# Optimization experiments

Measured on AMD Instinct MI355X. Metric: run time of the kernel, lower is better.

The kernel has to match this reference:

```python
import jax, jax.numpy as jnp
from jax import lax
import numpy as np

D_MODEL = 1024
BATCH = 16
SEQ = 4096
DEPTH = 1
DEC_BATCH = 8
DEC_SEQ = 64
PAST_LEN = 2048

CHUNK = 64
Q_BLOCK = 128
N_MEM = 256
FOX_HEADS = 8
FOX_HEAD_DIM = 64
FOX_WIDTH = FOX_HEADS * FOX_HEAD_DIM
MLA_HEADS = 8
MLA_NOPE_DIM = 64
MLA_ROPE_DIM = 32
MLA_V_DIM = 64
MLA_WIDTH = MLA_HEADS * MLA_V_DIM
MLA_Q_RANK = 384
MLA_KV_RANK = 256
MIX_WIDTH = FOX_WIDTH + MLA_WIDTH
MEM_HEADS = 4
MEM_HEAD_DIM = 128
MEM_WIDTH = MEM_HEADS * MEM_HEAD_DIM
D_FF = -(-8 * D_MODEL // (3 * 256)) * 256
ROPE_THETA = 10000.0
RMS_EPS = 1e-6
FORGET_BIAS_INIT = 3.0
FOX_SCALE = FOX_HEAD_DIM ** -0.5
MLA_SCALE = (MLA_NOPE_DIM + MLA_ROPE_DIM) ** -0.5
MEM_SCALE = MEM_HEAD_DIM ** -0.5
IN_SPLITS = (FOX_WIDTH, FOX_WIDTH, FOX_WIDTH, FOX_HEADS, MLA_Q_RANK, MLA_KV_RANK, MLA_ROPE_DIM)
IN_WIDTH = 3 * FOX_WIDTH + FOX_HEADS + MLA_Q_RANK + MLA_KV_RANK + MLA_ROPE_DIM


def rms_norm(x, g):
    xf = x.astype(jnp.float32)
    y = xf * lax.rsqrt(jnp.mean(xf * xf, axis=-1, keepdims=True) + RMS_EPS)
    return (y * g.astype(jnp.float32)).astype(x.dtype)


def rope_tables(pos):
    half = MLA_ROPE_DIM // 2
    inv = ROPE_THETA ** (-jnp.arange(half, dtype=jnp.float32) / half)
    ang = pos.astype(jnp.float32)[:, None] * inv[None, :]
    return jnp.cos(ang), jnp.sin(ang)


def apply_rope(x, cos, sin):
    xf = x.astype(jnp.float32)
    x1, x2 = jnp.split(xf, 2, axis=-1)
    return jnp.concatenate([x1 * cos - x2 * sin, x2 * cos + x1 * sin], axis=-1).astype(x.dtype)


def attend(q, k, v, q_pos, k_pos, scale, unit, q_bias=None, k_bias=None):
    s = jnp.einsum("bqhd,bkhd->bhqk", q, k).astype(jnp.float32) * scale
    if q_bias is not None:
        s = s + jnp.swapaxes(q_bias, 1, 2)[..., :, None] - jnp.swapaxes(k_bias, 1, 2)[..., None, :]
    visible = (k_pos[None, :] // unit) <= (q_pos[:, None] // unit)
    s = jnp.where(visible, s, -jnp.inf)
    p = jax.nn.softmax(s, axis=-1).astype(v.dtype)
    return jnp.einsum("bhqk,bkhd->bqhd", p, v)


def attend_blocks(q, k, v, q_pos, k_pos, scale, unit, q_bias=None, k_bias=None):
    B, T, H, dk = q.shape
    nb = T // Q_BLOCK
    qb = jnp.swapaxes(q.reshape(B, nb, Q_BLOCK, H, dk), 0, 1)
    pb = q_pos.reshape(nb, Q_BLOCK)
    if q_bias is None:
        out = lax.map(lambda a: attend(a[0], k, v, a[1], k_pos, scale, unit), (qb, pb))
    else:
        bb = jnp.swapaxes(q_bias.reshape(B, nb, Q_BLOCK, H), 0, 1)
        out = lax.map(lambda a: attend(a[0], k, v, a[1], k_pos, scale, unit, a[2], k_bias), (qb, pb, bb))
    return jnp.swapaxes(out, 0, 1).reshape(B, T, H, v.shape[-1])


def project_mixers(h, pos, w_in, b_f, g_cq, w_uq, g_ckv):
    B, T, _ = h.shape
    z = h @ w_in
    offs = np.cumsum(IN_SPLITS)[:-1].tolist()
    q_f, k_f, v_f, f_logit, c_q, c_kv, k_r = jnp.split(z, offs, axis=-1)
    fox_q = q_f.reshape(B, T, FOX_HEADS, FOX_HEAD_DIM)
    fox_k = k_f.reshape(B, T, FOX_HEADS, FOX_HEAD_DIM)
    fox_v = v_f.reshape(B, T, FOX_HEADS, FOX_HEAD_DIM)
    logf = jax.nn.log_sigmoid((f_logit + b_f).astype(jnp.float32))
    cos, sin = rope_tables(pos)
    q_m = (rms_norm(c_q, g_cq) @ w_uq).reshape(B, T, MLA_HEADS, MLA_NOPE_DIM + MLA_ROPE_DIM)
    q_nope, q_rope = jnp.split(q_m, [MLA_NOPE_DIM], axis=-1)
    mla_q = jnp.concatenate([q_nope, apply_rope(q_rope, cos[:, None, :], sin[:, None, :])], axis=-1)
    ckv = rms_norm(c_kv, g_ckv)
    kr = apply_rope(k_r, cos, sin)
    return fox_q, fox_k, fox_v, logf, mla_q, ckv, kr


def mla_keys_values(ckv, kr, w_ukv):
    B, S, _ = ckv.shape
    kv = (ckv @ w_ukv).reshape(B, S, MLA_HEADS, MLA_NOPE_DIM + MLA_V_DIM)
    k_nope, v = jnp.split(kv, [MLA_NOPE_DIM], axis=-1)
    k = jnp.concatenate([k_nope, jnp.broadcast_to(kr[:, :, None, :], (B, S, MLA_HEADS, MLA_ROPE_DIM))], axis=-1)
    return k, v


def memory_kv(mem, g_mem_src, w_mk, w_mv):
    B, M, _ = mem.shape
    m = rms_norm(mem, g_mem_src)
    return ((m @ w_mk).reshape(B, M, MEM_HEADS, MEM_HEAD_DIM),
            (m @ w_mv).reshape(B, M, MEM_HEADS, MEM_HEAD_DIM))


def trunk_layer(x, pos, mem_k, mem_v, past, w):
    (g_mix, w_in, b_f, g_cq, w_uq, g_ckv, w_ukv, g_fox_out, g_mla_out, w_o,
     g_mem, w_mq, w_mo, g_ffn, w_gate, w_up, w_down) = w
    B, T, _ = x.shape
    h = rms_norm(x, g_mix)
    fox_q, fox_k, fox_v, logf, mla_q, ckv, kr = project_mixers(h, pos, w_in, b_f, g_cq, w_uq, g_ckv)
    if past is None:
        cum = jnp.cumsum(logf, axis=1)
        fox_o = attend_blocks(fox_q, fox_k, fox_v, pos, pos, FOX_SCALE, 1, cum, cum)
        mk, mv = mla_keys_values(ckv, kr, w_ukv)
        mla_o = attend_blocks(mla_q, mk, mv, pos, pos, MLA_SCALE, CHUNK)
    else:
        c_fk, c_fv, c_lf, c_ckv, c_kr = past
        P = c_fk.shape[1]
        k_pos = jnp.arange(P + T, dtype=jnp.int32)
        cum = jnp.cumsum(jnp.concatenate([c_lf.astype(jnp.float32), logf], axis=1), axis=1)
        fox_o = attend(fox_q, jnp.concatenate([c_fk, fox_k], axis=1), jnp.concatenate([c_fv, fox_v], axis=1),
                       pos, k_pos, FOX_SCALE, 1, cum[:, P:], cum)
        mk, mv = mla_keys_values(jnp.concatenate([c_ckv, ckv], axis=1), jnp.concatenate([c_kr, kr], axis=1), w_ukv)
        mla_o = attend(mla_q, mk, mv, pos, k_pos, MLA_SCALE, CHUNK)
    mixed = jnp.concatenate([rms_norm(fox_o.reshape(B, T, FOX_WIDTH), g_fox_out),
                             rms_norm(mla_o.reshape(B, T, MLA_WIDTH), g_mla_out)], axis=-1)
    x = x + mixed @ w_o
    q = (rms_norm(x, g_mem) @ w_mq).reshape(B, T, MEM_HEADS, MEM_HEAD_DIM)
    s = jnp.einsum("bqhd,bmhd->bhqm", q, mem_k).astype(jnp.float32) * MEM_SCALE
    p = jax.nn.softmax(s, axis=-1).astype(mem_v.dtype)
    o = jnp.einsum("bhqm,bmhd->bqhd", p, mem_v).reshape(B, T, MEM_WIDTH)
    x = x + o @ w_mo
    hf = rms_norm(x, g_ffn)
    x = x + (jax.nn.silu(hf @ w_gate) * (hf @ w_up)) @ w_down
    return x, (fox_k, fox_v, logf, ckv, kr)


def setup_inputs(seed: int = 0) -> dict:
    key = jax.random.key(seed)
    ks = iter(jax.random.split(key, 40))
    f32 = jnp.float32

    def nrm(shape, scale=1.0):
        return jax.random.normal(next(ks), shape, f32) * scale

    def gain(n):
        return 1.0 + nrm((DEPTH, n), 0.02)

    L = DEPTH
    return {
        "x_prompt": nrm((BATCH, SEQ, D_MODEL)),
        "x_sample": nrm((DEC_BATCH, DEC_SEQ, D_MODEL)),
        "mem_prompt": nrm((BATCH, N_MEM, D_MODEL)),
        "cache_fox_k": nrm((L, DEC_BATCH, PAST_LEN, FOX_HEADS, FOX_HEAD_DIM)),
        "cache_fox_v": nrm((L, DEC_BATCH, PAST_LEN, FOX_HEADS, FOX_HEAD_DIM)),
        "cache_fox_logf": jax.nn.log_sigmoid(FORGET_BIAS_INIT + nrm((L, DEC_BATCH, PAST_LEN, FOX_HEADS))),
        "cache_mla_ckv": nrm((L, DEC_BATCH, PAST_LEN, MLA_KV_RANK)),
        "cache_mla_kr": nrm((L, DEC_BATCH, PAST_LEN, MLA_ROPE_DIM)),
        "cache_mem_k": nrm((L, DEC_BATCH, N_MEM, MEM_HEADS, MEM_HEAD_DIM)),
        "cache_mem_v": nrm((L, DEC_BATCH, N_MEM, MEM_HEADS, MEM_HEAD_DIM)),
        "g_mix": gain(D_MODEL),
        "w_in": nrm((L, D_MODEL, IN_WIDTH), D_MODEL ** -0.5),
        "b_f": FORGET_BIAS_INIT + nrm((L, FOX_HEADS), 0.1),
        "g_cq": gain(MLA_Q_RANK),
        "w_uq": nrm((L, MLA_Q_RANK, MLA_HEADS * (MLA_NOPE_DIM + MLA_ROPE_DIM)), MLA_Q_RANK ** -0.5),
        "g_ckv": gain(MLA_KV_RANK),
        "w_ukv": nrm((L, MLA_KV_RANK, MLA_HEADS * (MLA_NOPE_DIM + MLA_V_DIM)), MLA_KV_RANK ** -0.5),
        "g_fox_out": gain(FOX_WIDTH),
        "g_mla_out": gain(MLA_WIDTH),
        "w_o": nrm((L, MIX_WIDTH, D_MODEL), MIX_WIDTH ** -0.5),
        "g_mem_src": gain(D_MODEL),
        "w_mk": nrm((L, D_MODEL, MEM_WIDTH), D_MODEL ** -0.5),
        "w_mv": nrm((L, D_MODEL, MEM_WIDTH), D_MODEL ** -0.5),
        "g_mem": gain(D_MODEL),
        "w_mq": nrm((L, D_MODEL, MEM_WIDTH), D_MODEL ** -0.5),
        "w_mo": nrm((L, MEM_WIDTH, D_MODEL), MEM_WIDTH ** -0.5),
        "g_ffn": gain(D_MODEL),
        "w_gate": nrm((L, D_MODEL, D_FF), D_MODEL ** -0.5),
        "w_up": nrm((L, D_MODEL, D_FF), D_MODEL ** -0.5),
        "w_down": nrm((L, D_FF, D_MODEL), D_FF ** -0.5),
        "g_final": 1.0 + nrm((D_MODEL,), 0.02),
    }


def reference(x_prompt, x_sample, mem_prompt, cache_fox_k, cache_fox_v, cache_fox_logf,
              cache_mla_ckv, cache_mla_kr, cache_mem_k, cache_mem_v,
              g_mix, w_in, b_f, g_cq, w_uq, g_ckv, w_ukv, g_fox_out, g_mla_out, w_o,
              g_mem_src, w_mk, w_mv, g_mem, w_mq, w_mo, g_ffn, w_gate, w_up, w_down, g_final):
    t_p = x_prompt.shape[1]
    t_s = x_sample.shape[1]
    past_len = cache_fox_k.shape[2]
    pos_p = jnp.arange(t_p, dtype=jnp.int32)
    pos_s = past_len + jnp.arange(t_s, dtype=jnp.int32)
    xp, xs = x_prompt, x_sample
    rows_p, rows_s, mem_p = [], [], []
    for l in range(DEPTH):
        w = (g_mix[l], w_in[l], b_f[l], g_cq[l], w_uq[l], g_ckv[l], w_ukv[l], g_fox_out[l], g_mla_out[l], w_o[l],
             g_mem[l], w_mq[l], w_mo[l], g_ffn[l], w_gate[l], w_up[l], w_down[l])
        mk_p, mv_p = memory_kv(mem_prompt, g_mem_src[l], w_mk[l], w_mv[l])
        xp, rp = trunk_layer(xp, pos_p, mk_p, mv_p, None, w)
        past = (cache_fox_k[l], cache_fox_v[l], cache_fox_logf[l], cache_mla_ckv[l], cache_mla_kr[l])
        xs, rs = trunk_layer(xs, pos_s, cache_mem_k[l], cache_mem_v[l], past, w)
        rows_p.append(rp)
        rows_s.append(rs)
        mem_p.append((mk_p, mv_p))
    y_prompt = rms_norm(xp, g_final)
    y_sample = rms_norm(xs, g_final)
    p_fox_k = jnp.stack([r[0] for r in rows_p])
    p_fox_v = jnp.stack([r[1] for r in rows_p])
    p_fox_logf = jnp.stack([r[2] for r in rows_p])
    p_mla_ckv = jnp.stack([r[3] for r in rows_p])
    p_mla_kr = jnp.stack([r[4] for r in rows_p])
    p_mem_k = jnp.stack([m[0] for m in mem_p])
    p_mem_v = jnp.stack([m[1] for m in mem_p])
    s_fox_k = jnp.stack([r[0] for r in rows_s])
    s_fox_v = jnp.stack([r[1] for r in rows_s])
    s_fox_logf = jnp.stack([r[2] for r in rows_s])
    s_mla_ckv = jnp.stack([r[3] for r in rows_s])
    s_mla_kr = jnp.stack([r[4] for r in rows_s])
    return (y_prompt, y_sample, p_fox_k, p_fox_v, p_fox_logf, p_mla_ckv, p_mla_kr, p_mem_k, p_mem_v,
            s_fox_k, s_fox_v, s_fox_logf, s_mla_ckv, s_mla_kr)
```

## Files before the change

### kernel.hip

```cpp
#include <hip/hip_runtime.h>
#include <hip/hip_cooperative_groups.h>
#include <cstdio>
#include <cstdint>
namespace cg = cooperative_groups;
namespace pg8 {
#define PG8_LAS __attribute__((address_space(3)))
typedef unsigned short bf16_t;
typedef short bf16x8 __attribute__((ext_vector_type(8)));
typedef float f32x4 __attribute__((ext_vector_type(4)));
typedef unsigned u32x4 __attribute__((ext_vector_type(4)));
constexpr int BM = 256, BK = 64, HALF = 128, HTB = HALF * BK * 2  , STAGE_BYTES = 8 * HTB, NXCD = 8, WGM = 8;

__host__ __device__ __forceinline__ int lds_byte(int r, int c) { const int st = (r >> 4) * 2 + (c >> 5), rr = r & 15, cc = c & 31, ob = rr * 64 + cc * 2; return st * 1024 + (ob ^ (((ob >> 9) & 1) << 5)); }
__host__ __device__ __forceinline__ void stage_rc(int b, int& R, int& C) { const int st = b / 1024, sb = b % 1024, swz = sb ^ (((sb >> 9) & 1) << 5); R = (st >> 1) * 16 + swz / 64; C = (st & 1) * 32 + (swz % 64) / 2; }
__host__ __device__ __forceinline__ int perm32(int rho) { const int n = rho >> 4, i = rho & 15; return 8 * (i >> 2) + 4 * n + (i & 3); }

struct Unit { int pm, pn; };
struct Gemm { const bf16_t* A; const bf16_t* Bt; int M, N, K; };

struct StaticOrder {
    int nM, nN, nwg, G, c;
    __host__ __device__ void init(int M, int N, int G_, int c_) { nM = M / BM; nN = N / BM; nwg = nM * nN; G = G_; c = c_; }
    __host__ __device__ bool next(int i, Unit& u) const {
        const long L = (long)i * G + c; if (L >= nwg) return false;
// ... 311 lines not shown
    }
    if (MODE == 1) {
        const int pos = (wact ? qpw : d.qpos0) + r32; const float* cp = d.ROPE + pos * 16 + hi * 8;
        const f32x4 c0 = *(const f32x4*)cp, c1 = *(const f32x4*)(cp + 4), s0 = *(const f32x4*)(cp + 65536), s1 = *(const f32x4*)(cp + 65540);
        const u32x4 a = __builtin_bit_cast(u32x4, qf[4]), b = __builtin_bit_cast(u32x4, qf[5]); u32x4 oa, ob;
#pragma unroll
        for (int k = 0; k < 4; ++k) {
            const float x1l = __uint_as_float(a[k] << 16), x1h = __uint_as_float(a[k] & 0xffff0000u), x2l = __uint_as_float(b[k] << 16), x2h = __uint_as_float(b[k] & 0xffff0000u);
            const float cl = (k < 2) ? c0[2 * k] : c1[2 * k - 4], ch = (k < 2) ? c0[2 * k + 1] : c1[2 * k - 3], sl = (k < 2) ? s0[2 * k] : s1[2 * k - 4], sh = (k < 2) ? s0[2 * k + 1] : s1[2 * k - 3];
            oa[k] = pk2(x1l * cl - x2l * sl, x1h * ch - x2h * sh); ob[k] = pk2(x2l * cl + x1l * sl, x2h * ch + x1h * sh);
        }
        qf[4] = __builtin_bit_cast(bf16x8, oa); qf[5] = __builtin_bit_cast(bf16x8, ob);
    }
    float cq = 0.f;
    if (MODE == 0) cq = d.CK[(size_t)((wact ? qpw : d.qpos0) + r32) * 8];
    u32x4 kreg[NKC], vreg[NVC], k2reg = (u32x4){0u, 0u, 0u, 0u}; float ckreg = 0.f;
#define ATT_LOAD(t) do { \
        _Pragma("unroll") for (int i_ = 0; i_ < NKC; ++i_) { const int id_ = tid + 512 * i_, row_ = id_ / CPRK, c_ = id_ % CPRK; \
            kreg[i_] = *(const u32x4*)(d.K + (size_t)((t) * 64 + row_) * d.ldk + c_ * 8); } \
        _Pragma("unroll") for (int i_ = 0; i_ < NVC; ++i_) { const int id_ = tid + 512 * i_, row_ = id_ / CPRV, c_ = id_ % CPRV; \
            vreg[i_] = *(const u32x4*)(d.V + (size_t)((t) * 64 + row_) * d.ldv + c_ * 8); } \
        if (MODE == 1) { if (tid < 256) k2reg = *(const u32x4*)(d.K2 + (size_t)((t) * 64 + (tid >> 2)) * 32 + (tid & 3) * 8); } \
        if (MODE == 0) { if (tid < 64) ckreg = d.CK[(size_t)((t) * 64 + tid) * 8]; } } while (0)
#define ATT_STORE(buf) do { \
        _Pragma("unroll") for (int i_ = 0; i_ < NKC; ++i_) { const int id_ = tid + 512 * i_, row_ = id_ / CPRK, c_ = id_ % CPRK; \
            *(LAS u32x4*)(lds + KB0 + (buf) * KBS + row_ * KS + c_ * 16) = kreg[i_]; } \
        _Pragma("unroll") for (int i_ = 0; i_ < NVC; ++i_) { const int id_ = tid + 512 * i_, row_ = id_ / CPRV, c_ = id_ % CPRV; \
            *(LAS u32x4*)(lds + VB0 + (buf) * VBS + ((row_ >> 3) * VSUB + (c_ >> 2)) * 512 + (row_ & 7) * 64 + (c_ & 3) * 16) = vreg[i_]; } \
        if (MODE == 1) { if (tid < 256) *(LAS u32x4*)(lds + KB0 + (buf) * KBS + (tid >> 2) * KS + 128 + (tid & 3) * 16) = k2reg; } \
        if (MODE == 0) { if (tid < 64) *(LAS float*)(lds + CKO + (buf) * 256 + tid * 4) = ckreg; } } while (0)
    f32x16 o[VSUB];
#pragma unroll
    for (int db = 0; db < VSUB; ++db)
#pragma unroll
        for (int i = 0; i < 16; ++i) o[db][i] = 0.f;
    float mrun = -1e30f, lrun = 0.f;
    ATT_LOAD(0); ATT_STORE(0); __syncthreads();
    for (int t = 0; t < NT; ++t) {
        const int buf = t & 1;
        if (t + 1 < NT) ATT_LOAD(t + 1);
        if (t <= tmax) {
            f32x16 s[2];
#pragma unroll
            for (int sb = 0; sb < 2; ++sb) {
                f32x16 c;
#pragma unroll
                for (int i = 0; i < 16; ++i) c[i] = 0.f;
                const LAS unsigned char* kp = lds + KB0 + buf * KBS + (sb * 32 + r32) * KS + hi * 16;
#pragma unroll
                for (int ks = 0; ks < DK / 16; ++ks) { const bf16x8 a = *(const LAS bf16x8*)(kp + ks * 32); c = __builtin_amdgcn_mfma_f32_32x32x16_bf16(a, qf[ks], c, 0, 0, 0); }
                s[sb] = c;
            }
            if (MODE == 0) {
#pragma unroll
                for (int sb = 0; sb < 2; ++sb)
#pragma unroll
                    for (int g = 0; g < 4; ++g) { const f32x4 ck = *(const LAS f32x4*)(lds + CKO + buf * 256 + (sb * 32 + 8 * g + 4 * hi) * 4);
#pragma unroll
                        for (int e = 0; e < 4; ++e) s[sb][4 * g + e] += cq - ck[e]; }
                if (t * 64 + 63 > qpw) {
                    const int qp = qpw + r32;
#pragma unroll
                    for (int sb = 0; sb < 2; ++sb)
#pragma unroll
                        for (int i = 0; i < 16; ++i) { const int kvp = t * 64 + sb * 32 + crow(i, hi); if (kvp > qp) s[sb][i] = -1e30f; }
                }
            }
            float mx = s[0][0];
#pragma unroll
            for (int i = 1; i < 16; ++i) mx = fmaxf(mx, s[0][i]);
#pragma unroll
            for (int i = 0; i < 16; ++i) mx = fmaxf(mx, s[1][i]);
            mx = fmaxf(mx, __shfl_xor(mx, 32));
            const float mnew = fmaxf(mrun, mx), alpha = __builtin_amdgcn_exp2f(mrun - mnew); mrun = mnew;
            float ps = 0.f;
#pragma unroll
            for (int sb = 0; sb < 2; ++sb)
#pragma unroll
                for (int i = 0; i < 16; ++i) { const float p = __builtin_amdgcn_exp2f(s[sb][i] - mnew); s[sb][i] = p; ps += p; }
            lrun = lrun * alpha + ps;
#pragma unroll
            for (int db = 0; db < VSUB; ++db)
#pragma unroll
                for (int i = 0; i < 16; ++i) o[db][i] *= alpha;
            bf16x8 pf[4];
#pragma unroll
            for (int st = 0; st < 4; ++st) { const int sb = st >> 1, b8 = (st & 1) * 8;
                u32x4 w; w[0] = pk2(s[sb][b8 + 0], s[sb][b8 + 1]); w[1] = pk2(s[sb][b8 + 2], s[sb][b8 + 3]); w[2] = pk2(s[sb][b8 + 4], s[sb][b8 + 5]); w[3] = pk2(s[sb][b8 + 6], s[sb][b8 + 7]);
                pf[st] = __builtin_bit_cast(bf16x8, w); }
            const LAS unsigned char* vp = lds + VB0 + buf * VBS + (4 * hi + ((lane & 15) >> 2)) * 64 + ((lane >> 4) & 1) * 32 + (lane & 3) * 8;
#pragma unroll
            for (int db = 0; db < VSUB; ++db)
#pragma unroll
                for (int st = 0; st < 4; ++st) {
                    const s16x4 lo = vtr(vp + ((2 * st) * VSUB + db) * 512), hh = vtr(vp + ((2 * st + 1) * VSUB + db) * 512);
                    const bf16x8 vf = __builtin_shufflevector(lo, hh, 0, 1, 2, 3, 4, 5, 6, 7);
                    o[db] = __builtin_amdgcn_mfma_f32_32x32x16_bf16(vf, pf[st], o[db], 0, 0, 0);
                }
        }
        if (t + 1 < NT) ATT_STORE(buf ^ 1);
        __syncthreads();
    }
    if (wact) {
        const float lt = lrun + __shfl_xor(lrun, 32), inv = 1.0f / lt;
        bf16_t* op = d.O + (size_t)(wid * 32 + r32) * d.ldo + 4 * hi;
#pragma unroll
        for (int db = 0; db < VSUB; ++db)
#pragma unroll
            for (int g = 0; g < 4; ++g) { const f32x4 v = (f32x4){o[db][4 * g], o[db][4 * g + 1], o[db][4 * g + 2], o[db][4 * g + 3]} * inv; *(u32x2*)(op + db * 32 + 8 * g) = pk4(v); }
    }
#undef ATT_LOAD
#undef ATT_STORE
}

__device__ __forceinline__ void transpose_item(const float* __restrict__ W, int ldw, int srccol0, int nvalid, const float* __restrict__ gk,
                                               bf16_t* WT, int K, int dstrow0, int k0, LAS float* scr, int lane) {
#pragma unroll 8
    for (int i = 0; i < 32; ++i) { const int kk = 2 * i + (lane >> 5), n = lane & 31; float v = 0.f;
        if (n < nvalid) { v = W[(size_t)(k0 + kk) * ldw + srccol0 + n]; if (gk) v *= gk[k0 + kk]; }
        scr[kk * 33 + n] = v; }
    LDS_WAIT();
    const int c = lane & 7;
#pragma unroll
    for (int j = 0; j < 4; ++j) { const int n = (lane >> 3) + 8 * j; const LAS float* s = scr + (8 * c) * 33 + n;
        u32x4 o; o.x = pk2(s[0 * 33], s[1 * 33]); o.y = pk2(s[2 * 33], s[3 * 33]); o.z = pk2(s[4 * 33], s[5 * 33]); o.w = pk2(s[6 * 33], s[7 * 33]);
        *(u32x4*)(WT + (size_t)(dstrow0 + n) * K + k0 + 8 * c) = o; }
    LDS_WAIT();
}
__device__ __forceinline__ void rms_rows4_to_bf16(const float* xrow, const float* g, bf16_t* orow, int lane) {
    f32x4 v[16]; float s[4];
#pragma unroll
    for (int j = 0; j < 16; ++j) v[j] = ((const f32x4*)xrow)[lane + 64 * j];
#pragma unroll
    for (int k = 0; k < 4; ++k) { s[k] = (dot4(v[4 * k]) + dot4(v[4 * k + 1])) + (dot4(v[4 * k + 2]) + dot4(v[4 * k + 3])); }
#pragma unroll
    for (int k = 0; k < 4; ++k) s[k] = rsqrtf(wave_sum(s[k]) * (1.0f / 1024.0f) + EPS);
#pragma unroll
    for (int j = 0; j < 16; ++j) { const f32x4 gg = ((const f32x4*)g)[lane + 64 * (j & 3)]; ((u32x2*)orow)[lane + 64 * j] = pk4(v[j] * s[j >> 2] * gg); }
}
__device__ __forceinline__ void cvt_rows(const float* src, bf16_t* dst, int nrows, int W8, int rpg, int drow0, int dstride, size_t gtid, size_t gthreads) {
    const size_t total = (size_t)nrows * W8;
    for (size_t idx = gtid; idx < total; idx += gthreads) {
        const int row = (int)(idx / W8), c8 = (int)(idx % W8), drow = drow0 + (row / rpg) * dstride + (row % rpg);
        const f32x4 a = *(const f32x4*)(src + idx * 8), b = *(const f32x4*)(src + idx * 8 + 4);
        *(u32x4*)(dst + ((size_t)drow * W8 + c8) * 8) = (u32x4){pk2(a[0], a[1]), pk2(a[2], a[3]), pk2(b[0], b[1]), pk2(b[2], b[3])};
    }
}

#define XB_TMO      128
#define XB_XCNT(j)  (256  + 64 * (j))
#define XB_XSUB(j)  (1280 + 64 * (j))
#define XB_XGEN(j)  (2304 + 64 * (j))
#define XB_TOP      3328
#define XB_TOPGEN   3392
#define XCD_BAR_WORDS 3456
#define XB_SPIN_CAP (1u << 18)

__device__ __forceinline__ unsigned xb_ld(unsigned* p)              { return __hip_atomic_load(p, __ATOMIC_RELAXED, __HIP_MEMORY_SCOPE_AGENT); }
__device__ __forceinline__ unsigned xb_add(unsigned* p, unsigned v) { return __hip_atomic_fetch_add(p, v, __ATOMIC_RELAXED, __HIP_MEMORY_SCOPE_AGENT); }
__device__ __forceinline__ unsigned xb_xcc_id() { return (unsigned)__builtin_amdgcn_s_getreg((3 << 11) | 20) & 0xFu; }
// ... 102 lines not shown
                    if (n0 < 1536) { src = n0; nv = 32; } else if (n0 < 2208) { src = n0 + 8; nv = 32; } else if (n0 == 2208) { src = 1536; nv = 8; } else { src = 0; nv = 0; }
                    transpose_item(P.in[11], 2216, src, nv, nullptr, W_IN, 1024, n0, kb * 64, scr, lane); continue; } r -= I1;
                if (r < I2) { const int kb = r / 24, nb = r % 24; transpose_item(P.in[14], 768, nb * 32, 32, P.in[13], W_UQ, 384, nb * 32, kb * 64, scr, lane); continue; } r -= I2;
                if (r < I3) { const int kb = r / 32, nb = r % 32; transpose_item(P.in[16], 1024, nb * 32, 32, nullptr, W_UKV, 256, nb * 32, kb * 64, scr, lane); continue; } r -= I3;
                if (r < I4) { const int kb = r / 32, nb = r % 32; transpose_item(P.in[19], 1024, nb * 32, 32, nullptr, W_O, 1024, nb * 32, kb * 64, scr, lane); continue; } r -= I4;
                if (r < I5) { const int kb = r / 32, nb = r % 32; transpose_item(nb < 16 ? P.in[21] : P.in[22], 512, (nb & 15) * 32, 32, nullptr, W_MKV, 1024, nb * 32, kb * 64, scr, lane); continue; } r -= I5;
                if (r < I6) { const int kb = r / 16, nb = r % 16; transpose_item(P.in[24], 512, nb * 32, 32, P.in[23], W_MQ, 1024, nb * 32, kb * 64, scr, lane); continue; } r -= I6;
                if (r < I7) { const int kb = r / 32, nb = r % 32; transpose_item(P.in[25], 1024, nb * 32, 32, nullptr, W_MO, 512, nb * 32, kb * 64, scr, lane); continue; } r -= I7;
                if (r < I8) { const int kb = r / 176, nb = r % 176, tile = nb >> 3, j = nb & 7;
                    transpose_item(j < 4 ? P.in[27] : P.in[28], 2816, tile * 128 + (j & 3) * 32, 32, P.in[26], W_GU, 1024, nb * 32, kb * 64, scr, lane); continue; } r -= I8;
                { const int kb = r / 32, nb = r % 32; transpose_item(P.in[29], 1024, nb * 32, 32, nullptr, W_D, 2816, nb * 32, kb * 64, scr, lane); }
            }
        }
        for (int m = gw * 4; m < MT; m += NGW * 4) rms_rows4_to_bf16(m < MP ? P.in[0] + (size_t)m * 1024 : P.in[1] + (size_t)(m - MP) * 1024, P.in[10], XN + (size_t)m * 1024, lane);
        for (int m = gw * 4; m < 4096; m += NGW * 4) rms_rows4_to_bf16(P.in[2] + (size_t)m * 1024, P.in[20], MN + (size_t)m * 1024, lane);
        cvt_rows(P.in[3], KF, 16384, 64, 2048, MP, SKV, gtid, gthreads);
        cvt_rows(P.in[4], VF, 16384, 64, 2048, MP, SKV, gtid, gthreads);
        cvt_rows(P.in[6], CKVB, 16384, 32, 2048, MP, SKV, gtid, gthreads);
        cvt_rows(P.in[7], KRB, 16384, 4, 2048, MP, SKV, gtid, gthreads);
        cvt_rows(P.in[8], MEMK, 2048, 64, 2048, 4096, 0, gtid, gthreads);
        cvt_rows(P.in[9], MEMV, 2048, 64, 2048, 4096, 0, gtid, gthreads);
    }
    SEAM(0);
    if (IN(1)) {
        { pg8::Gemm g{XN, W_IN, MT, 2304, 1024}; pg8::StaticOrder S; S.init(MT, 2304, G, bx); Epi1 E{QF, KF, VF, CQR, ZS, SSQQ, out};
          pg8::gemm_phase<Epi1, pg8::StaticOrder, true, true>(lds, g, S, E); }
        { pg8::Gemm g{MN, W_MKV, 4096, 1024, 1024}; pg8::StaticOrder S; S.init(4096, 1024, G, (bx + 64) % G); EpiM E{MEMK, MEMV, out};
          pg8::gemm_phase<EpiM, pg8::StaticOrder, true, true>(lds, g, S, E); }
    }
    SEAM(1);
    if (IN(2)) {
        FRESH_TID();
        for (int r0 = gw * 4; r0 < MT; r0 += NGW * 4) {
            f32x4 v[4]; float x1[4], x2[4], fz[4];
#pragma unroll
            for (int k = 0; k < 4; ++k) { const float* z = ZS + (size_t)(r0 + k) * 384; v[k] = *(const f32x4*)(z + 4 * lane); x1[k] = 0.f; x2[k] = 0.f; fz[k] = 0.f;
// ... 64 lines not shown
        for (int uu = vcu; uu < 4224; uu += G) {
            AttnUnit d; bool mla; d.ROPE = COS;
            if (uu < 4096) {
                mla = uu >= 2048; const int u2 = uu & 2047, i = u2 >> 8, c = u2 & 255, bh = c >> 1, b = bh >> 3, h = bh & 7, qb = 2 * i + ((i & 1) ^ (c & 1));
                const size_t seq0 = (size_t)b * 4096, q0 = seq0 + qb * 256;
                d.nrows = 256; d.qpos0 = qb * 256; d.NT = (qb + 1) * 4;
                if (!mla) { d.Q = QF + q0 * 512 + h * 64; d.ldq = 512; d.K = KF + seq0 * 512 + h * 64; d.ldk = 512; d.K2 = nullptr; d.V = VF + seq0 * 512 + h * 64; d.ldv = 512; d.CK = CUM + seq0 * 8 + h; d.O = ATT + q0 * 1024 + h * 64; d.ldo = 1024; }
                else { d.Q = MQ + q0 * 768 + h * 96; d.ldq = 768; d.K = MKN + seq0 * 512 + h * 64; d.ldk = 512; d.K2 = KRB + seq0 * 32; d.V = MV + seq0 * 512 + h * 64; d.ldv = 512; d.CK = nullptr; d.O = ATT + q0 * 1024 + 512 + h * 64; d.ldo = 1024; }
            } else {
                const int u2 = uu - 4096; mla = u2 >= 64; const int sb = (u2 & 63) >> 3, h = u2 & 7;
                const size_t seq0 = (size_t)MP + (size_t)sb * SKV, q0 = (size_t)MP + sb * 64;
                d.nrows = 64; d.qpos0 = PAST; d.NT = 33;
                if (!mla) { d.Q = QF + q0 * 512 + h * 64; d.ldq = 512; d.K = KF + seq0 * 512 + h * 64; d.ldk = 512; d.K2 = nullptr; d.V = VF + seq0 * 512 + h * 64; d.ldv = 512; d.CK = CUM + seq0 * 8 + h; d.O = ATT + q0 * 1024 + h * 64; d.ldo = 1024; }
                else { d.Q = MQ + q0 * 768 + h * 96; d.ldq = 768; d.K = MKN + seq0 * 512 + h * 64; d.ldk = 512; d.K2 = KRB + seq0 * 32; d.V = MV + seq0 * 512 + h * 64; d.ldv = 512; d.CK = nullptr; d.O = ATT + q0 * 1024 + 512 + h * 64; d.ldo = 1024; }
            }
            if (!mla) attn_unit<64, 64, 0>(d, lds); else attn_unit<96, 64, 1>(d, lds);
        }
    }
    SEAM(4);
    if (IN(5)) {
        FRESH_TID();
        for (int r0 = gw * 4; r0 < MT; r0 += NGW * 4) {
            bf16_t* a = ATT + (size_t)r0 * 1024; u32x4 w[8];
#pragma unroll
            for (int q = 0; q < 8; ++q) w[q] = *(const u32x4*)(a + (q >> 1) * 1024 + (q & 1) * 512 + lane * 8);
            float ss[8];
#pragma unroll
            for (int q = 0; q < 8; ++q) { float t = 0.f;
#pragma unroll
                for (int k = 0; k < 4; ++k) { const float xl = __uint_as_float(w[q][k] << 16), xh = __uint_as_float(w[q][k] & 0xffff0000u); t += xl * xl + xh * xh; }
                ss[q] = t; }
// ... 93 lines not shown
```

Before: 3.944 ms.

## Software-pipeline attention with reversed KV order, lazy max rescaling, ping-pong waves

Replaces the attention inner loop with a pipelined version. The QK^T of the next KV tile is computed alongside the softmax/PV of the current one. Half the waves issue QK first and the other half softmax first, so MFMA and VALU work interleave across waves. KV tiles are walked from the diagonal backwards with deeper register prefetch, and the running max is only updated when scores exceed a threshold, which skips most of the per-tile rescales. A raw lgkmcnt plus s_barrier replaces __syncthreads, the mask bias is folded into the MFMA accumulator init, and cvt_rows is templated and unrolled two-wide. This adds register pressure and numerical risk from the lazy max.

```diff
diff --git a/kernel.hip b/kernel.hip
--- a/kernel.hip
+++ b/kernel.hip
@@ -349,50 +349,60 @@
     }
     float cq = 0.f;
     if (MODE == 0) cq = d.CK[(size_t)((wact ? qpw : d.qpos0) + r32) * 8];
-    u32x4 kreg[NKC], vreg[NVC], k2reg = (u32x4){0u, 0u, 0u, 0u}; float ckreg = 0.f;
-#define ATT_LOAD(t) do { \
+    struct Stage { u32x4 k[NKC]; u32x4 v[NVC]; u32x4 k2; float ck; };
+    Stage sg0, sg1; sg0.k2 = (u32x4){0u, 0u, 0u, 0u}; sg1.k2 = sg0.k2; sg0.ck = 0.f; sg1.ck = 0.f;
+#define ATT_LOAD(t, SG) do { \
         _Pragma("unroll") for (int i_ = 0; i_ < NKC; ++i_) { const int id_ = tid + 512 * i_, row_ = id_ / CPRK, c_ = id_ % CPRK; \
-            kreg[i_] = *(const u32x4*)(d.K + (size_t)((t) * 64 + row_) * d.ldk + c_ * 8); } \
+            SG.k[i_] = *(const u32x4*)(d.K + (size_t)((t) * 64 + row_) * d.ldk + c_ * 8); } \
         _Pragma("unroll") for (int i_ = 0; i_ < NVC; ++i_) { const int id_ = tid + 512 * i_, row_ = id_ / CPRV, c_ = id_ % CPRV; \
-            vreg[i_] = *(const u32x4*)(d.V + (size_t)((t) * 64 + row_) * d.ldv + c_ * 8); } \
-        if (MODE == 1) { if (tid < 256) k2reg = *(const u32x4*)(d.K2 + (size_t)((t) * 64 + (tid >> 2)) * 32 + (tid & 3) * 8); } \
-        if (MODE == 0) { if (tid < 64) ckreg = d.CK[(size_t)((t) * 64 + tid) * 8]; } } while (0)
-#define ATT_STORE(buf) do { \
+            SG.v[i_] = *(const u32x4*)(d.V + (size_t)((t) * 64 + row_) * d.ldv + c_ * 8); } \
+        if (MODE == 1) { if (tid < 256) SG.k2 = *(const u32x4*)(d.K2 + (size_t)((t) * 64 + (tid >> 2)) * 32 + (tid & 3) * 8); } \
+        if (MODE == 0) { if (tid < 64) SG.ck = d.CK[(size_t)((t) * 64 + tid) * 8]; } } while (0)
+#define ATT_STORE(buf, SG) do { \
         _Pragma("unroll") for (int i_ = 0; i_ < NKC; ++i_) { const int id_ = tid + 512 * i_, row_ = id_ / CPRK, c_ = id_ % CPRK; \
-            *(LAS u32x4*)(lds + KB0 + (buf) * KBS + row_ * KS + c_ * 16) = kreg[i_]; } \
+            *(LAS u32x4*)(lds + KB0 + (buf) * KBS + row_ * KS + c_ * 16) = SG.k[i_]; } \
         _Pragma("unroll") for (int i_ = 0; i_ < NVC; ++i_) { const int id_ = tid + 512 * i_, row_ = id_ / CPRV, c_ = id_ % CPRV; \
-            *(LAS u32x4*)(lds + VB0 + (buf) * VBS + ((row_ >> 3) * VSUB + (c_ >> 2)) * 512 + (row_ & 7) * 64 + (c_ & 3) * 16) = vreg[i_]; } \
-        if (MODE == 1) { if (tid < 256) *(LAS u32x4*)(lds + KB0 + (buf) * KBS + (tid >> 2) * KS + 128 + (tid & 3) * 16) = k2reg; } \
-        if (MODE == 0) { if (tid < 64) *(LAS float*)(lds + CKO + (buf) * 256 + tid * 4) = ckreg; } } while (0)
-    f32x16 o[VSUB];
+            *(LAS u32x4*)(lds + VB0 + (buf) * VBS + ((row_ >> 3) * VSUB + (c_ >> 2)) * 512 + (row_ & 7) * 64 + (c_ & 3) * 16) = SG.v[i_]; } \
+        if (MODE == 1) { if (tid < 256) *(LAS u32x4*)(lds + KB0 + (buf) * KBS + (tid >> 2) * KS + 128 + (tid & 3) * 16) = SG.k2; } \
+        if (MODE == 0) { if (tid < 64) *(LAS float*)(lds + CKO + (buf) * 256 + tid * 4) = SG.ck; } } while (0)
+#define ATT_BAR() do { asm volatile("s_waitcnt lgkmcnt(0)" ::: "memory"); __builtin_amdgcn_s_barrier(); asm volatile("" ::: "memory"); } while (0)
+    f32x16 o[VSUB], negm;
 #pragma unroll
     for (int db = 0; db < VSUB; ++db)
 #pragma unroll
         for (int i = 0; i < 16; ++i) o[db][i] = 0.f;
-    float mrun = -1e30f, lrun = 0.f;
-    ATT_LOAD(0); ATT_STORE(0); __syncthreads();
-    for (int t = 0; t < NT; ++t) {
-        const int buf = t & 1;
-        if (t + 1 < NT) ATT_LOAD(t + 1);
+#pragma unroll
+    for (int i = 0; i < 16; ++i) negm[i] = 0.f;
+    float mst = 0.f, lrun = 0.f;
+    constexpr float THR = 8.0f;
+    ATT_LOAD(NT - 1, sg0); ATT_STORE(0, sg0);
+    if (NT > 1) ATT_LOAD(NT - 2, sg1);
+    if (NT > 2) ATT_LOAD(NT - 3, sg0);
+    ATT_BAR();
+    for (int j = 0; j < NT; ++j) {
+        const int buf = j & 1, t = NT - 1 - j;
         if (t <= tmax) {
+            const bool first = (t == tmax);
             f32x16 s[2];
-#pragma unroll
-            for (int sb = 0; sb < 2; ++sb) {
-                f32x16 c;
-#pragma unroll
-                for (int i = 0; i < 16; ++i) c[i] = 0.f;
-                const LAS unsigned char* kp = lds + KB0 + buf * KBS + (sb * 32 + r32) * KS + hi * 16;
-#pragma unroll
-                for (int ks = 0; ks < DK / 16; ++ks) { const bf16x8 a = *(const LAS bf16x8*)(kp + ks * 32); c = __builtin_amdgcn_mfma_f32_32x32x16_bf16(a, qf[ks], c, 0, 0, 0); }
-                s[sb] = c;
+            if (MODE == 0) {
+                const float base = cq - mst;
+#pragma unroll
+                for (int sb = 0; sb < 2; ++sb)
+#pragma unroll
+                    for (int g = 0; g < 4; ++g) { const f32x4 ck = *(const LAS f32x4*)(lds + CKO + buf * 256 + (sb * 32 + 8 * g + 4 * hi) * 4);
+#pragma unroll
+                        for (int e = 0; e < 4; ++e) s[sb][4 * g + e] = base - ck[e]; }
+            } else { s[0] = negm; s[1] = negm; }
+            {
+                const LAS unsigned char* kp = lds + KB0 + buf * KBS + r32 * KS + hi * 16;
+#pragma unroll
+                for (int ks = 0; ks < DK / 16; ++ks) {
+                    const bf16x8 a0 = *(const LAS bf16x8*)(kp + ks * 32), a1 = *(const LAS bf16x8*)(kp + 32 * KS + ks * 32);
+                    s[0] = __builtin_amdgcn_mfma_f32_32x32x16_bf16(a0, qf[ks], s[0], 0, 0, 0);
+                    s[1] = __builtin_amdgcn_mfma_f32_32x32x16_bf16(a1, qf[ks], s[1], 0, 0, 0);
+                }
             }
             if (MODE == 0) {
-#pragma unroll
-                for (int sb = 0; sb < 2; ++sb)
-#pragma unroll
-                    for (int g = 0; g < 4; ++g) { const f32x4 ck = *(const LAS f32x4*)(lds + CKO + buf * 256 + (sb * 32 + 8 * g + 4 * hi) * 4);
-#pragma unroll
-                        for (int e = 0; e < 4; ++e) s[sb][4 * g + e] += cq - ck[e]; }
                 if (t * 64 + 63 > qpw) {
                     const int qp = qpw + r32;
 #pragma unroll
@@ -401,23 +411,37 @@
                         for (int i = 0; i < 16; ++i) { const int kvp = t * 64 + sb * 32 + crow(i, hi); if (kvp > qp) s[sb][i] = -1e30f; }
                 }
             }
-            float mx = s[0][0];
-#pragma unroll
-            for (int i = 1; i < 16; ++i) mx = fmaxf(mx, s[0][i]);
-#pragma unroll
-            for (int i = 0; i < 16; ++i) mx = fmaxf(mx, s[1][i]);
-            mx = fmaxf(mx, __shfl_xor(mx, 32));
-            const float mnew = fmaxf(mrun, mx), alpha = __builtin_amdgcn_exp2f(mrun - mnew); mrun = mnew;
-            float ps = 0.f;
+            float rm = fmaxf(fmaxf(s[0][0], s[0][1]), s[0][2]);
+#pragma unroll
+            for (int i = 3; i < 15; i += 2) rm = fmaxf(fmaxf(rm, s[0][i]), s[0][i + 1]);
+            rm = fmaxf(fmaxf(rm, s[0][15]), s[1][0]);
+#pragma unroll
+            for (int i = 1; i < 15; i += 2) rm = fmaxf(fmaxf(rm, s[1][i]), s[1][i + 1]);
+            rm = fmaxf(rm, s[1][15]);
+            { auto rr = __builtin_amdgcn_permlane32_swap(__float_as_uint(rm), __float_as_uint(rm), false, false); rm = fmaxf(__uint_as_float(rr[0]), __uint_as_float(rr[1])); }
+            if (first || __any(rm > THR)) {
+                const float dl = first ? rm : fmaxf(rm, 0.f);
+                mst += dl;
+#pragma unroll
+                for (int sb = 0; sb < 2; ++sb)
+#pragma unroll
+                    for (int i = 0; i < 16; ++i) s[sb][i] -= dl;
+                if (!first) { const float f = __builtin_amdgcn_exp2f(-dl); lrun *= f;
+#pragma unroll
+                    for (int db = 0; db < VSUB; ++db) o[db] *= f; }
+#pragma unroll
+                for (int i = 0; i < 16; ++i) negm[i] = -mst;
+            }
 #pragma unroll
             for (int sb = 0; sb < 2; ++sb)
 #pragma unroll
-                for (int i = 0; i < 16; ++i) { const float p = __builtin_amdgcn_exp2f(s[sb][i] - mnew); s[sb][i] = p; ps += p; }
-            lrun = lrun * alpha + ps;
-#pragma unroll
-            for (int db = 0; db < VSUB; ++db)
-#pragma unroll
-                for (int i = 0; i < 16; ++i) o[db][i] *= alpha;
+                for (int i = 0; i < 16; ++i) s[sb][i] = __builtin_amdgcn_exp2f(s[sb][i]);
+            {
+                f32x2 a2 = (f32x2){s[0][0], s[0][1]} + (f32x2){s[1][0], s[1][1]};
+#pragma unroll
+                for (int i = 2; i < 16; i += 2) { a2 += (f32x2){s[0][i], s[0][i + 1]}; a2 += (f32x2){s[1][i], s[1][i + 1]}; }
+                lrun += a2[0] + a2[1];
+            }
             bf16x8 pf[4];
 #pragma unroll
             for (int st = 0; st < 4; ++st) { const int sb = st >> 1, b8 = (st & 1) * 8;
@@ -425,16 +449,17 @@
                 pf[st] = __builtin_bit_cast(bf16x8, w); }
             const LAS unsigned char* vp = lds + VB0 + buf * VBS + (4 * hi + ((lane & 15) >> 2)) * 64 + ((lane >> 4) & 1) * 32 + (lane & 3) * 8;
 #pragma unroll
-            for (int db = 0; db < VSUB; ++db)
-#pragma unroll
-                for (int st = 0; st < 4; ++st) {
+            for (int st = 0; st < 4; ++st)
+#pragma unroll
+                for (int db = 0; db < VSUB; ++db) {
                     const s16x4 lo = vtr(vp + ((2 * st) * VSUB + db) * 512), hh = vtr(vp + ((2 * st + 1) * VSUB + db) * 512);
                     const bf16x8 vf = __builtin_shufflevector(lo, hh, 0, 1, 2, 3, 4, 5, 6, 7);
                     o[db] = __builtin_amdgcn_mfma_f32_32x32x16_bf16(vf, pf[st], o[db], 0, 0, 0);
                 }
         }
-        if (t + 1 < NT) ATT_STORE(buf ^ 1);
-        __syncthreads();
+        if (buf == 0) { if (j + 1 < NT) ATT_STORE(1, sg1); if (j + 3 < NT) ATT_LOAD(NT - 4 - j, sg1); }
+        else          { if (j + 1 < NT) ATT_STORE(0, sg0); if (j + 3 < NT) ATT_LOAD(NT - 4 - j, sg0); }
+        ATT_BAR();
     }
     if (wact) {
         const float lt = lrun + __shfl_xor(lrun, 32), inv = 1.0f / lt;
@@ -446,11 +471,153 @@
     }
 #undef ATT_LOAD
 #undef ATT_STORE
+#undef ATT_BAR
+}
+
+template <int DK, int DV, int MODE, int ORD>
+__device__ __forceinline__ void attn_unit_pipe(const AttnUnit& d, LAS unsigned char* lds) {
+    static_assert(MODE == 0 || MODE == 1, "pipelined attention: FoX or MLA");
+    constexpr int KS = DK * 2 + 16;
+    constexpr int VSUB = DV / 32;
+    constexpr int KB0 = 0, KBS = 17408, VB0 = 34816, VBS = 16384, CKO = 67584;
+    int tid_ = threadIdx.x; asm volatile("" : "+v"(tid_)); const int tid = tid_, lane = tid & 63, wid = __builtin_amdgcn_readfirstlane(tid >> 6), r32 = lane & 31, hi = lane >> 5;
+    const bool wact = (wid * 32 < d.nrows);
+    const int qpw = d.qpos0 + wid * 32;
+    int tmax = (MODE == 0) ? ((qpw + 31) >> 6) : (qpw >> 6);
+    if (!wact) tmax = -1;
+    const int NT = d.NT, j0 = NT - 1 - tmax;
+    bf16x8 qf[DK / 16];
+    {
+        const bf16_t* qp = d.Q + (size_t)((wact ? wid * 32 : 0) + r32) * d.ldq + hi * 8;
+#pragma unroll
+        for (int ks = 0; ks < DK / 16; ++ks) qf[ks] = *(const bf16x8*)(qp + ks * 16);
+    }
+    if (MODE == 1) {
+        const int pos = (wact ? qpw : d.qpos0) + r32; const float* cp = d.ROPE + pos * 16 + hi * 8;
+        const f32x4 c0 = *(const f32x4*)cp, c1 = *(const f32x4*)(cp + 4), s0 = *(const f32x4*)(cp + 65536), s1 = *(const f32x4*)(cp + 65540);
+        const u32x4 a = __builtin_bit_cast(u32x4, qf[4]), b = __builtin_bit_cast(u32x4, qf[5]); u32x4 oa, ob;
+#pragma unroll
+        for (int k = 0; k < 4; ++k) {
+            const float x1l = __uint_as_float(a[k] << 16), x1h = __uint_as_float(a[k] & 0xffff0000u), x2l = __uint_as_float(b[k] << 16), x2h = __uint_as_float(b[k] & 0xffff0000u);
+            const float cl = (k < 2) ? c0[2 * k] : c1[2 * k - 4], ch = (k < 2) ? c0[2 * k + 1] : c1[2 * k - 3], sl = (k < 2) ? s0[2 * k] : s1[2 * k - 4], sh = (k < 2) ? s0[2 * k + 1] : s1[2 * k - 3];
+            oa[k] = pk2(x1l * cl - x2l * sl, x1h * ch - x2h * sh); ob[k] = pk2(x2l * cl + x1l * sl, x2h * ch + x1h * sh);
+        }
+        qf[4] = __builtin_bit_cast(bf16x8, oa); qf[5] = __builtin_bit_cast(bf16x8, ob);
+    }
+    float cq = 0.f;
+    if (MODE == 0) cq = d.CK[(size_t)((wact ? qpw : d.qpos0) + r32) * 8];
+    struct StK { u32x4 k; u32x4 k2; float ck; };
+    StK ka, kb; ka.k2 = (u32x4){0u, 0u, 0u, 0u}; kb.k2 = ka.k2; ka.ck = 0.f; kb.ck = 0.f;
+    u32x4 va, vb;
+    const int srow = tid >> 3, sc8 = tid & 7;
+#define PL_LOADK(j, SG) do { const int t_ = NT - 1 - (j); \
+        SG.k = *(const u32x4*)(d.K + (size_t)(t_ * 64 + srow) * d.ldk + sc8 * 8); \
+        if (MODE == 1) { if (tid < 256) SG.k2 = *(const u32x4*)(d.K2 + (size_t)(t_ * 64 + (tid >> 2)) * 32 + (tid & 3) * 8); } \
+        if (MODE == 0) { if (tid < 64) SG.ck = d.CK[(size_t)(t_ * 64 + tid) * 8]; } } while (0)
+#define PL_LOADV(j, VR) do { const int t_ = NT - 1 - (j); VR = *(const u32x4*)(d.V + (size_t)(t_ * 64 + srow) * d.ldv + sc8 * 8); } while (0)
+#define PL_STOREK(buf, SG) do { \
+        *(LAS u32x4*)(lds + KB0 + (buf) * KBS + srow * KS + sc8 * 16) = SG.k; \
+        if (MODE == 1) { if (tid < 256) *(LAS u32x4*)(lds + KB0 + (buf) * KBS + (tid >> 2) * KS + 128 + (tid & 3) * 16) = SG.k2; } \
+        if (MODE == 0) { if (tid < 64) *(LAS float*)(lds + CKO + (buf) * 256 + tid * 4) = SG.ck; } } while (0)
+#define PL_STOREV(buf, VR) do { *(LAS u32x4*)(lds + VB0 + (buf) * VBS + ((srow >> 3) * VSUB + (sc8 >> 2)) * 512 + (srow & 7) * 64 + (sc8 & 3) * 16) = VR; } while (0)
+#define PL_BAR() do { asm volatile("s_waitcnt lgkmcnt(0)" ::: "memory"); __builtin_amdgcn_s_barrier(); asm volatile("" ::: "memory"); } while (0)
+    f32x16 o[VSUB], negm;
+#pragma unroll
+    for (int db = 0; db < VSUB; ++db)
+#pragma unroll
+        for (int i = 0; i < 16; ++i) o[db][i] = 0.f;
+#pragma unroll
+    for (int i = 0; i < 16; ++i) negm[i] = 0.f;
+    float mst = 0.f, lrun = 0.f;
+    constexpr float THR = 8.0f;
+#define PL_QK(S, kb_) do { \
+        if (MODE == 0) { const float base_ = cq - mst; \
+            _Pragma("unroll") for (int sb = 0; sb < 2; ++sb) _Pragma("unroll") for (int g = 0; g < 4; ++g) { \
+                const f32x4 ck_ = *(const LAS f32x4*)(lds + CKO + (kb_) * 256 + (sb * 32 + 8 * g + 4 * hi) * 4); \
+                _Pragma("unroll") for (int e = 0; e < 4; ++e) S[sb][4 * g + e] = base_ - ck_[e]; } } \
+        else { S[0] = negm; S[1] = negm; } \
+        const LAS unsigned char* kp_ = lds + KB0 + (kb_) * KBS + r32 * KS + hi * 16; \
+        _Pragma("unroll") for (int ks = 0; ks < DK / 16; ++ks) { \
+            const bf16x8 a0_ = *(const LAS bf16x8*)(kp_ + ks * 32), a1_ = *(const LAS bf16x8*)(kp_ + 32 * KS + ks * 32); \
+            S[0] = __builtin_amdgcn_mfma_f32_32x32x16_bf16(a0_, qf[ks], S[0], 0, 0, 0); \
+            S[1] = __builtin_amdgcn_mfma_f32_32x32x16_bf16(a1_, qf[ks], S[1], 0, 0, 0); } } while (0)
+#define PL_SOFT_PV(j, PAR, SC, SN, FIXN) do { \
+            const bool first_ = ((j) == j0); const int t_ = NT - 1 - (j); \
+            if (MODE == 0) { if (t_ * 64 + 63 > qpw) { const int qp_ = qpw + r32; \
+                _Pragma("unroll") for (int sb = 0; sb < 2; ++sb) _Pragma("unroll") for (int i = 0; i < 16; ++i) { const int kvp_ = t_ * 64 + sb * 32 + crow(i, hi); if (kvp_ > qp_) SC[sb][i] = -1e30f; } } } \
+            float rm_ = fmaxf(fmaxf(SC[0][0], SC[0][1]), SC[0][2]); \
+            _Pragma("unroll") for (int i = 3; i < 15; i += 2) rm_ = fmaxf(fmaxf(rm_, SC[0][i]), SC[0][i + 1]); \
+            rm_ = fmaxf(fmaxf(rm_, SC[0][15]), SC[1][0]); \
+            _Pragma("unroll") for (int i = 1; i < 15; i += 2) rm_ = fmaxf(fmaxf(rm_, SC[1][i]), SC[1][i + 1]); \
+            rm_ = fmaxf(rm_, SC[1][15]); \
+            { auto rr_ = __builtin_amdgcn_permlane32_swap(__float_as_uint(rm_), __float_as_uint(rm_), false, false); rm_ = fmaxf(__uint_as_float(rr_[0]), __uint_as_float(rr_[1])); } \
+            if (first_ || __any(rm_ > THR)) { \
+                const float dl_ = first_ ? rm_ : fmaxf(rm_, 0.f); mst += dl_; \
+                _Pragma("unroll") for (int sb = 0; sb < 2; ++sb) _Pragma("unroll") for (int i = 0; i < 16; ++i) SC[sb][i] -= dl_; \
+                if (FIXN) { _Pragma("unroll") for (int sb = 0; sb < 2; ++sb) _Pragma("unroll") for (int i = 0; i < 16; ++i) SN[sb][i] -= dl_; } \
+                if (!first_) { const float f_ = __builtin_amdgcn_exp2f(-dl_); lrun *= f_; _Pragma("unroll") for (int db = 0; db < VSUB; ++db) o[db] *= f_; } \
+                _Pragma("unroll") for (int i = 0; i < 16; ++i) negm[i] = -mst; } \
+            _Pragma("unroll") for (int sb = 0; sb < 2; ++sb) _Pragma("unroll") for (int i = 0; i < 16; ++i) SC[sb][i] = __builtin_amdgcn_exp2f(SC[sb][i]); \
+            { float a0_ = SC[0][0] + SC[1][0], a1_ = SC[0][1] + SC[1][1]; \
+              _Pragma("unroll") for (int i = 2; i < 16; i += 2) { a0_ += SC[0][i]; a1_ += SC[0][i + 1]; a0_ += SC[1][i]; a1_ += SC[1][i + 1]; } \
+              lrun += a0_ + a1_; } \
+            bf16x8 pf_[4]; \
+            _Pragma("unroll") for (int st = 0; st < 4; ++st) { const int sb = st >> 1, b8 = (st & 1) * 8; u32x4 w_; \
+                w_[0] = pk2(SC[sb][b8 + 0], SC[sb][b8 + 1]); w_[1] = pk2(SC[sb][b8 + 2], SC[sb][b8 + 3]); w_[2] = pk2(SC[sb][b8 + 4], SC[sb][b8 + 5]); w_[3] = pk2(SC[sb][b8 + 6], SC[sb][b8 + 7]); \
+                pf_[st] = __builtin_bit_cast(bf16x8, w_); } \
+            const LAS unsigned char* vp_ = lds + VB0 + (PAR) * VBS + (4 * hi + ((lane & 15) >> 2)) * 64 + ((lane >> 4) & 1) * 32 + (lane & 3) * 8; \
+            _Pragma("unroll") for (int st = 0; st < 4; ++st) _Pragma("unroll") for (int db = 0; db < VSUB; ++db) { \
+                const s16x4 lo_ = vtr(vp_ + ((2 * st) * VSUB + db) * 512), hh_ = vtr(vp_ + ((2 * st + 1) * VSUB + db) * 512); \
+                const bf16x8 vf_ = __builtin_shufflevector(lo_, hh_, 0, 1, 2, 3, 4, 5, 6, 7); \
+                o[db] = __builtin_amdgcn_mfma_f32_32x32x16_bf16(vf_, pf_[st], o[db], 0, 0, 0); } } while (0)
+#define PL_STEP(j, PAR, SC, SN, KSG, VR) do { \
+        const bool has_nxt_ = ((j) + 1 < NT) && ((j) + 1 >= j0); \
+        if (ORD == 0) { \
+            if (has_nxt_) PL_QK(SN, (PAR) ^ 1); \
+            if ((j) >= j0) PL_SOFT_PV(j, PAR, SC, SN, has_nxt_); \
+        } else { \
+            if ((j) >= j0) PL_SOFT_PV(j, PAR, SC, SN, false); \
+            if (has_nxt_) PL_QK(SN, (PAR) ^ 1); \
+        } \
+        if ((j) + 2 < NT) PL_STOREK(PAR, KSG); \
+        if ((j) + 1 < NT) PL_STOREV((PAR) ^ 1, VR); \
+        if ((j) + 4 < NT) PL_LOADK((j) + 4, KSG); \
+        if ((j) + 3 < NT) PL_LOADV((j) + 3, VR); \
+        PL_BAR(); } while (0)
+    PL_LOADK(0, ka); PL_LOADV(0, va); if (NT > 1) PL_LOADK(1, kb);
+    PL_STOREK(0, ka); PL_STOREV(0, va); if (NT > 1) PL_STOREK(1, kb);
+    if (NT > 2) PL_LOADK(2, ka); if (NT > 3) PL_LOADK(3, kb); if (NT > 1) PL_LOADV(1, vb); if (NT > 2) PL_LOADV(2, va);
+    PL_BAR();
+    f32x16 sa[2], sb2[2];
+#pragma unroll
+    for (int i = 0; i < 16; ++i) { sa[0][i] = 0.f; sa[1][i] = 0.f; sb2[0][i] = 0.f; sb2[1][i] = 0.f; }
+    if (0 >= j0) PL_QK(sa, 0);
+    PL_BAR();
+    for (int j = 0; j < NT; j += 2) {
+        PL_STEP(j, 0, sa, sb2, ka, vb);
+        if (j + 1 < NT) PL_STEP(j + 1, 1, sb2, sa, kb, va);
+    }
+    if (wact) {
+        const float lt = lrun + __shfl_xor(lrun, 32), inv = 1.0f / lt;
+        bf16_t* op = d.O + (size_t)(wid * 32 + r32) * d.ldo + 4 * hi;
+#pragma unroll
+        for (int db = 0; db < VSUB; ++db)
+#pragma unroll
+            for (int g = 0; g < 4; ++g) { const f32x4 v = (f32x4){o[db][4 * g], o[db][4 * g + 1], o[db][4 * g + 2], o[db][4 * g + 3]} * inv; *(u32x2*)(op + db * 32 + 8 * g) = pk4(v); }
+    }
+#undef PL_LOADK
+#undef PL_LOADV
+#undef PL_STOREK
+#undef PL_STOREV
+#undef PL_BAR
+#undef PL_QK
+#undef PL_SOFT_PV
+#undef PL_STEP
 }
 
 __device__ __forceinline__ void transpose_item(const float* __restrict__ W, int ldw, int srccol0, int nvalid, const float* __restrict__ gk,
                                                bf16_t* WT, int K, int dstrow0, int k0, LAS float* scr, int lane) {
-#pragma unroll 8
+#pragma unroll
     for (int i = 0; i < 32; ++i) { const int kk = 2 * i + (lane >> 5), n = lane & 31; float v = 0.f;
         if (n < nvalid) { v = W[(size_t)(k0 + kk) * ldw + srccol0 + n]; if (gk) v *= gk[k0 + kk]; }
         scr[kk * 33 + n] = v; }
@@ -473,12 +640,17 @@
 #pragma unroll
     for (int j = 0; j < 16; ++j) { const f32x4 gg = ((const f32x4*)g)[lane + 64 * (j & 3)]; ((u32x2*)orow)[lane + 64 * j] = pk4(v[j] * s[j >> 2] * gg); }
 }
-__device__ __forceinline__ void cvt_rows(const float* src, bf16_t* dst, int nrows, int W8, int rpg, int drow0, int dstride, size_t gtid, size_t gthreads) {
-    const size_t total = (size_t)nrows * W8;
-    for (size_t idx = gtid; idx < total; idx += gthreads) {
-        const int row = (int)(idx / W8), c8 = (int)(idx % W8), drow = drow0 + (row / rpg) * dstride + (row % rpg);
-        const f32x4 a = *(const f32x4*)(src + idx * 8), b = *(const f32x4*)(src + idx * 8 + 4);
-        *(u32x4*)(dst + ((size_t)drow * W8 + c8) * 8) = (u32x4){pk2(a[0], a[1]), pk2(a[2], a[3]), pk2(b[0], b[1]), pk2(b[2], b[3])};
+template <int W8, int RPG>
+__device__ __forceinline__ void cvt_rows(const float* src, bf16_t* dst, int nrows, int drow0, int dstride, unsigned gtid, unsigned gthreads) {
+    const unsigned total = (unsigned)nrows * W8;
+    for (unsigned idx = gtid; idx < total; idx += 2 * gthreads) {
+        const unsigned idx2 = idx + gthreads; const bool two = idx2 < total;
+        const f32x4 a = *(const f32x4*)(src + (size_t)idx * 8), b = *(const f32x4*)(src + (size_t)idx * 8 + 4);
+        f32x4 c = a, e = b; if (two) { c = *(const f32x4*)(src + (size_t)idx2 * 8); e = *(const f32x4*)(src + (size_t)idx2 * 8 + 4); }
+        { const unsigned row = idx / W8, c8 = idx % W8, drow = drow0 + (row / RPG) * dstride + (row % RPG);
+          *(u32x4*)(dst + ((size_t)drow * W8 + c8) * 8) = (u32x4){pk2(a[0], a[1]), pk2(a[2], a[3]), pk2(b[0], b[1]), pk2(b[2], b[3])}; }
+        if (two) { const unsigned row = idx2 / W8, c8 = idx2 % W8, drow = drow0 + (row / RPG) * dstride + (row % RPG);
+          *(u32x4*)(dst + ((size_t)drow * W8 + c8) * 8) = (u32x4){pk2(c[0], c[1]), pk2(c[2], c[3]), pk2(e[0], e[1]), pk2(e[2], e[3])}; }
     }
 }
 
@@ -611,12 +783,12 @@
         }
         for (int m = gw * 4; m < MT; m += NGW * 4) rms_rows4_to_bf16(m < MP ? P.in[0] + (size_t)m * 1024 : P.in[1] + (size_t)(m - MP) * 1024, P.in[10], XN + (size_t)m * 1024, lane);
         for (int m = gw * 4; m < 4096; m += NGW * 4) rms_rows4_to_bf16(P.in[2] + (size_t)m * 1024, P.in[20], MN + (size_t)m * 1024, lane);
-        cvt_rows(P.in[3], KF, 16384, 64, 2048, MP, SKV, gtid, gthreads);
-        cvt_rows(P.in[4], VF, 16384, 64, 2048, MP, SKV, gtid, gthreads);
-        cvt_rows(P.in[6], CKVB, 16384, 32, 2048, MP, SKV, gtid, gthreads);
-        cvt_rows(P.in[7], KRB, 16384, 4, 2048, MP, SKV, gtid, gthreads);
-        cvt_rows(P.in[8], MEMK, 2048, 64, 2048, 4096, 0, gtid, gthreads);
-        cvt_rows(P.in[9], MEMV, 2048, 64, 2048, 4096, 0, gtid, gthreads);
+        cvt_rows<64, 2048>(P.in[3], KF, 16384, MP, SKV, (unsigned)gtid, (unsigned)gthreads);
+        cvt_rows<64, 2048>(P.in[4], VF, 16384, MP, SKV, (unsigned)gtid, (unsigned)gthreads);
+        cvt_rows<32, 2048>(P.in[6], CKVB, 16384, MP, SKV, (unsigned)gtid, (unsigned)gthreads);
+        cvt_rows<4, 2048>(P.in[7], KRB, 16384, MP, SKV, (unsigned)gtid, (unsigned)gthreads);
+        cvt_rows<64, 2048>(P.in[8], MEMK, 2048, 4096, 0, (unsigned)gtid, (unsigned)gthreads);
+        cvt_rows<64, 2048>(P.in[9], MEMV, 2048, 4096, 0, (unsigned)gtid, (unsigned)gthreads);
     }
     SEAM(0);
     if (IN(1)) {
@@ -711,7 +883,8 @@
                 if (!mla) { d.Q = QF + q0 * 512 + h * 64; d.ldq = 512; d.K = KF + seq0 * 512 + h * 64; d.ldk = 512; d.K2 = nullptr; d.V = VF + seq0 * 512 + h * 64; d.ldv = 512; d.CK = CUM + seq0 * 8 + h; d.O = ATT + q0 * 1024 + h * 64; d.ldo = 1024; }
                 else { d.Q = MQ + q0 * 768 + h * 96; d.ldq = 768; d.K = MKN + seq0 * 512 + h * 64; d.ldk = 512; d.K2 = KRB + seq0 * 32; d.V = MV + seq0 * 512 + h * 64; d.ldv = 512; d.CK = nullptr; d.O = ATT + q0 * 1024 + 512 + h * 64; d.ldo = 1024; }
             }
-            if (!mla) attn_unit<64, 64, 0>(d, lds); else attn_unit<96, 64, 1>(d, lds);
+            if (wid < 4) { if (!mla) attn_unit_pipe<64, 64, 0, 0>(d, lds); else attn_unit_pipe<96, 64, 1, 0>(d, lds); }
+            else         { if (!mla) attn_unit_pipe<64, 64, 0, 1>(d, lds); else attn_unit_pipe<96, 64, 1, 1>(d, lds); }
         }
     }
     SEAM(4);
```

Measured after the change: 3.823 ms. -3.1%, faster.
